# Kernel optimization log

Measured on AMD Instinct MI355X. Metric: run time of the kernel, lower is better.

## Reference

```python
"""Hybrid bidirectional encoder layer (Hymba-style parallel head groups).

Each layer: adaLN-modulated LayerNorm of the residual stream feeds ONE combined
input projection whose columns are partitioned between a bidirectional
multi-scale retention head group (RetNet, chunkwise-recurrent form, one scan per
direction) and a multi-head latent attention head group (DeepSeek-V3 MLA with
low-rank q / kv compression and a decoupled shared rotary key). The two groups'
outputs are concatenated and mapped by ONE output projection, gated by adaLN and
added to the residual with DeepNorm post-normalisation. A squared-ReLU MLP
sub-layer follows with the same adaLN + DeepNorm treatment.

Inputs:  x_prompt (BATCH, SEQ, D_MODEL), x_sample (DEC_BATCH, DEC_SEQ, D_MODEL),
         c_prompt (BATCH, D_MODEL), c_sample (DEC_BATCH, D_MODEL), weights stacked
         over a leading DEPTH axis.
Outputs: (y_prompt (BATCH, SEQ, D_MODEL), y_sample (DEC_BATCH, DEC_SEQ, D_MODEL)).
"""
import jax, jax.numpy as jnp
from jax import lax

D_MODEL = 1024
BATCH = 2
SEQ = 16384
DEPTH = 1
DEC_BATCH = 4
DEC_SEQ = 8192

D_MIX = D_MODEL
RET_HEADS = 4
RET_HEAD_DIM = 128
RET_WIDTH = RET_HEADS * RET_HEAD_DIM
MLA_HEADS = 4
MLA_NOPE_DIM = 128
MLA_ROPE_DIM = 64
MLA_QK_DIM = MLA_NOPE_DIM + MLA_ROPE_DIM
MLA_V_DIM = 128
MLA_WIDTH = MLA_HEADS * MLA_V_DIM
Q_LORA = 384
KV_LORA = 256
D_FF = 4 * D_MODEL
D_IN = 4 * RET_WIDTH + Q_LORA + KV_LORA + MLA_ROPE_DIM
IN_SPLITS = (RET_WIDTH, 2 * RET_WIDTH, 3 * RET_WIDTH, 4 * RET_WIDTH,
             4 * RET_WIDTH + Q_LORA, 4 * RET_WIDTH + Q_LORA + KV_LORA)
CHUNK = 128
Q_BLOCK = 128
ROPE_BASE = 10000.0
LN_EPS = 1e-5
RMS_EPS = 1e-6
DEEPNORM_ALPHA = float((2 * DEPTH) ** 0.25)
DEEPNORM_BETA = float((8 * DEPTH) ** -0.25)
N_MOD = 6
MLA_SCALE = float(MLA_QK_DIM ** -0.5)


def layer_norm_plain(x):
    xf = x.astype(jnp.float32)
    mu = jnp.mean(xf, -1, keepdims=True)
    var = jnp.mean(jnp.square(xf - mu), -1, keepdims=True)
    return ((xf - mu) * lax.rsqrt(var + LN_EPS)).astype(x.dtype)


def layer_norm_affine(x, w, b):
    xf = x.astype(jnp.float32)
    mu = jnp.mean(xf, -1, keepdims=True)
    var = jnp.mean(jnp.square(xf - mu), -1, keepdims=True)
    return ((xf - mu) * lax.rsqrt(var + LN_EPS) * w + b).astype(x.dtype)


def rms_norm(x, w):
    xf = x.astype(jnp.float32)
    y = xf * lax.rsqrt(jnp.mean(xf * xf, -1, keepdims=True) + RMS_EPS)
    return (y * w).astype(x.dtype)


def apply_rotary(x):
    S, d = x.shape[1], x.shape[-1]
    inv = ROPE_BASE ** (-jnp.arange(0, d, 2, dtype=jnp.float32) / d)
    ang = jnp.arange(S, dtype=jnp.float32)[:, None] * inv[None, :]
    cos = jnp.cos(ang)[:, None, :]
    sin = jnp.sin(ang)[:, None, :]
    xf = x.astype(jnp.float32)
    x1, x2 = xf[..., : d // 2], xf[..., d // 2:]
    return jnp.concatenate([x1 * cos - x2 * sin, x1 * sin + x2 * cos], -1).astype(x.dtype)


def retention_chunkwise(q, k, v, log_gamma, include_diag):
    """Causal retention sum_{m<=n (or m<n)} gamma^(n-m) (q_n.k_m) v_m, chunkwise-recurrent.
    q, k: (B, S, H, dk); v: (B, S, H, dv); log_gamma: (H,) negative. Returns (B, S, H, dv) f32."""
    B, S, H, dk = q.shape
    dv = v.shape[-1]
    n = S // CHUNK
    idx = jnp.arange(CHUNK, dtype=jnp.float32)
    rel = idx[:, None] - idx[None, :]
    mask = (rel >= 0) if include_diag else (rel > 0)
    decay_in = jnp.where(mask[None], jnp.exp(log_gamma[:, None, None] * jnp.maximum(rel, 0.0)[None]), 0.0)
    decay_q = jnp.exp(log_gamma[:, None] * (idx[None, :] + 1.0))
    decay_k = jnp.exp(log_gamma[:, None] * (CHUNK - 1.0 - idx[None, :]))
    decay_chunk = jnp.exp(log_gamma * CHUNK)

    def chunks(t):
        return t.astype(jnp.float32).reshape(B, n, CHUNK, H, t.shape[-1]).transpose(1, 0, 3, 2, 4)

    def step(state, inp):
        qi, ki, vi = inp
        s = jnp.einsum('bhid,bhjd->bhij', qi, ki) * decay_in[None]
        inner = jnp.einsum('bhij,bhje->bhie', s, vi)
        cross = jnp.einsum('bhid,bhde->bhie', qi, state) * decay_q[None, :, :, None]
        new_state = state * decay_chunk[None, :, None, None] + jnp.einsum(
            'bhjd,bhje->bhde', ki * decay_k[None, :, :, None], vi)
        return new_state, inner + cross

    state0 = jnp.zeros((B, H, dk, dv), jnp.float32)
    _, out = lax.scan(step, state0, (chunks(q), chunks(k), chunks(v)))
    return out.transpose(1, 0, 3, 2, 4).reshape(B, S, H, dv)


def bidirectional_retention(q, k, v, log_gamma_f, log_gamma_b):
    fwd = retention_chunkwise(q, k, v, log_gamma_f, True)
    bwd = retention_chunkwise(q[:, ::-1], k[:, ::-1], v[:, ::-1], log_gamma_b, False)[:, ::-1]
    return fwd + bwd


def head_group_norm(y, w):
    B, S, H, dv = y.shape
    mu = jnp.mean(y, -1, keepdims=True)
    var = jnp.mean(jnp.square(y - mu), -1, keepdims=True)
    return ((y - mu) * lax.rsqrt(var + LN_EPS)).reshape(B, S, H * dv) * w


def latent_attention(c_q, c_kv, k_rope, q_norm_w, w_uq, kv_norm_w, w_ukv):
    """Bidirectional MLA. c_q: (B,S,Q_LORA), c_kv: (B,S,KV_LORA), k_rope: (B,S,MLA_ROPE_DIM)."""
    B, S, _ = c_q.shape
    q = (rms_norm(c_q, q_norm_w) @ w_uq).reshape(B, S, MLA_HEADS, MLA_QK_DIM)
    q = jnp.concatenate([q[..., :MLA_NOPE_DIM], apply_rotary(q[..., MLA_NOPE_DIM:])], -1) * MLA_SCALE
    kv = (rms_norm(c_kv, kv_norm_w) @ w_ukv).reshape(B, S, MLA_HEADS, MLA_NOPE_DIM + MLA_V_DIM)
    k_nope, v = kv[..., :MLA_NOPE_DIM], kv[..., MLA_NOPE_DIM:]
    k_pe = jnp.broadcast_to(apply_rotary(k_rope[:, :, None, :]), (B, S, MLA_HEADS, MLA_ROPE_DIM))
    k = jnp.concatenate([k_nope, k_pe], -1)
    nq = S // Q_BLOCK
    qb = q.reshape(B, nq, Q_BLOCK, MLA_HEADS, MLA_QK_DIM).transpose(1, 0, 2, 3, 4)

    def attend(q_blk):
        s = jnp.einsum('bqhd,bkhd->bhqk', q_blk, k).astype(jnp.float32)
        p = jax.nn.softmax(s, axis=-1).astype(v.dtype)
        return jnp.einsum('bhqk,bkhd->bqhd', p, v)

    o = lax.map(attend, qb)
    return o.transpose(1, 0, 2, 3, 4).reshape(B, S, MLA_WIDTH)


def encoder_layer(x, c, w_ada, b_ada, w_in, ret_decay_f, ret_decay_b, ret_gn_w,
                  q_norm_w, w_uq, kv_norm_w, w_ukv, w_o, ln1_w, ln1_b,
                  w_up, w_down, ln2_w, ln2_b):
    B, S, _ = x.shape
    mod = (jax.nn.silu(c) @ w_ada + b_ada)[:, None, :]
    sh1, sc1, g1, sh2, sc2, g2 = jnp.split(mod, N_MOD, axis=-1)

    h = layer_norm_plain(x) * (1.0 + sc1) + sh1
    r_q, r_k, r_v, r_g, c_q, c_kv, k_rope = jnp.split(h @ w_in, IN_SPLITS, axis=-1)
    heads = lambda t: t.reshape(B, S, RET_HEADS, RET_HEAD_DIM)
    rq = apply_rotary(heads(r_q))
    rk = apply_rotary(heads(r_k)) * (RET_HEAD_DIM ** -0.5)
    lg_f = jax.nn.log_sigmoid(ret_decay_f.astype(jnp.float32))
    lg_b = jax.nn.log_sigmoid(ret_decay_b.astype(jnp.float32))
    ret = bidirectional_retention(rq, rk, heads(r_v), lg_f, lg_b)
    ret = (jax.nn.silu(r_g) * head_group_norm(ret, ret_gn_w)).astype(x.dtype)
    att = latent_attention(c_q, c_kv, k_rope, q_norm_w, w_uq, kv_norm_w, w_ukv)
    mix = jnp.concatenate([ret, att], -1) @ w_o
    x = layer_norm_affine(DEEPNORM_ALPHA * x + g1 * mix, ln1_w, ln1_b)

    h = layer_norm_plain(x) * (1.0 + sc2) + sh2
    ff = jnp.square(jax.nn.relu(h @ w_up)) @ w_down
    return layer_norm_affine(DEEPNORM_ALPHA * x + g2 * ff, ln2_w, ln2_b)


def encoder_trunk(x, c, w_ada, b_ada, w_in, ret_decay_f, ret_decay_b, ret_gn_w,
                  q_norm_w, w_uq, kv_norm_w, w_ukv, w_o, ln1_w, ln1_b,
                  w_up, w_down, ln2_w, ln2_b):
    for l in range(DEPTH):
        x = encoder_layer(x, c, w_ada[l], b_ada[l], w_in[l], ret_decay_f[l], ret_decay_b[l],
                          ret_gn_w[l], q_norm_w[l], w_uq[l], kv_norm_w[l], w_ukv[l], w_o[l],
                          ln1_w[l], ln1_b[l], w_up[l], w_down[l], ln2_w[l], ln2_b[l])
    return x


def setup_inputs(seed: int = 0) -> dict:
    key = jax.random.key(seed)
    ks = jax.random.split(key, 24)
    nrm = lambda k, shape, s: jax.random.normal(k, shape, jnp.float32) * s
    L = DEPTH
    hidx = jnp.arange(RET_HEADS, dtype=jnp.float32)
    dec_f = jnp.log(2.0 ** (5.0 + hidx) - 1.0)
    dec_b = jnp.log(2.0 ** (5.5 + hidx) - 1.0)
    return {
        "x_prompt": nrm(ks[0], (BATCH, SEQ, D_MODEL), 1.0),
        "x_sample": nrm(ks[1], (DEC_BATCH, DEC_SEQ, D_MODEL), 1.0),
        "c_prompt": nrm(ks[2], (BATCH, D_MODEL), 1.0),
        "c_sample": nrm(ks[3], (DEC_BATCH, D_MODEL), 1.0),
        "w_ada": nrm(ks[4], (L, D_MODEL, N_MOD * D_MODEL), D_MODEL ** -0.5),
        "b_ada": nrm(ks[5], (L, N_MOD * D_MODEL), 0.01),
        "w_in": nrm(ks[6], (L, D_MODEL, D_IN), D_MODEL ** -0.5),
        "ret_decay_f": dec_f + nrm(ks[7], (L, RET_HEADS), 0.01),
        "ret_decay_b": dec_b + nrm(ks[8], (L, RET_HEADS), 0.01),
        "ret_gn_w": 1.0 + nrm(ks[9], (L, RET_WIDTH), 0.01),
        "q_norm_w": 1.0 + nrm(ks[10], (L, Q_LORA), 0.01),
        "w_uq": nrm(ks[11], (L, Q_LORA, MLA_HEADS * MLA_QK_DIM), Q_LORA ** -0.5),
        "kv_norm_w": 1.0 + nrm(ks[12], (L, KV_LORA), 0.01),
        "w_ukv": nrm(ks[13], (L, KV_LORA, MLA_HEADS * (MLA_NOPE_DIM + MLA_V_DIM)), KV_LORA ** -0.5),
        "w_o": nrm(ks[14], (L, D_MIX, D_MODEL), (D_MIX ** -0.5) * DEEPNORM_BETA),
        "ln1_w": 1.0 + nrm(ks[15], (L, D_MODEL), 0.01),
        "ln1_b": nrm(ks[16], (L, D_MODEL), 0.01),
        "w_up": nrm(ks[17], (L, D_MODEL, D_FF), D_MODEL ** -0.5),
        "w_down": nrm(ks[18], (L, D_FF, D_MODEL), (D_FF ** -0.5) * DEEPNORM_BETA),
        "ln2_w": 1.0 + nrm(ks[19], (L, D_MODEL), 0.01),
        "ln2_b": nrm(ks[20], (L, D_MODEL), 0.01),
    }


def reference(x_prompt, x_sample, c_prompt, c_sample, w_ada, b_ada, w_in, ret_decay_f,
              ret_decay_b, ret_gn_w, q_norm_w, w_uq, kv_norm_w, w_ukv, w_o, ln1_w, ln1_b,
              w_up, w_down, ln2_w, ln2_b):
    y_prompt = encoder_trunk(x_prompt, c_prompt, w_ada, b_ada, w_in, ret_decay_f, ret_decay_b,
                             ret_gn_w, q_norm_w, w_uq, kv_norm_w, w_ukv, w_o, ln1_w, ln1_b,
                             w_up, w_down, ln2_w, ln2_b)
    y_sample = encoder_trunk(x_sample, c_sample, w_ada, b_ada, w_in, ret_decay_f, ret_decay_b,
                             ret_gn_w, q_norm_w, w_uq, kv_norm_w, w_ukv, w_o, ln1_w, ln1_b,
                             w_up, w_down, ln2_w, ln2_b)
    return (y_prompt, y_sample)
```

## Files before the change

### kernel.hip

```cpp
#include <hip/hip_runtime.h>
#include <hip/hip_cooperative_groups.h>
#include <cstdio>
#include <cstdint>
namespace cg = cooperative_groups;

#define LAS __attribute__((address_space(3)))
typedef unsigned short bf16_t;
typedef short bf16x8 __attribute__((ext_vector_type(8)));
typedef short s16x4 __attribute__((ext_vector_type(4)));
typedef float f32x4 __attribute__((ext_vector_type(4)));
typedef float f32x16 __attribute__((ext_vector_type(16)));
typedef unsigned u32x4 __attribute__((ext_vector_type(4)));
typedef unsigned u32x2 __attribute__((ext_vector_type(2)));

constexpr int DM = 1024, NTOK = 65536, NIN = 2816, FF = 4096, NMOD = 6144;
constexpr float LN_EPS = 1e-5f, RMS_EPS = 1e-6f;
constexpr float DN_ALPHA = 1.189207115002721f;
constexpr size_t MiB = 1u << 20;
constexpr size_t WS_WIN = 0;
constexpr size_t WS_WUQ = 6 * MiB;
constexpr size_t WS_WUKV = 7 * MiB;
constexpr size_t WS_WO = 8 * MiB;
constexpr size_t WS_WUP = 10 * MiB;
constexpr size_t WS_WDN = 18 * MiB;
constexpr size_t WS_COS64 = 26 * MiB, WS_SIN64 = 30 * MiB;
constexpr size_t WS_COS32 = 34 * MiB, WS_SIN32 = 36 * MiB;
constexpr size_t WS_MOD = 38 * MiB;
constexpr size_t WS_RSTDQ = 38 * MiB + 512 * 1024, WS_RSTDKV = 39 * MiB;
constexpr size_t WS_XN = 40 * MiB;
constexpr size_t WS_R = 168 * MiB;
constexpr size_t WS_Q = 168 * MiB;
constexpr size_t WS_KV = 264 * MiB;
constexpr size_t WS_KPE = 392 * MiB;
constexpr size_t WS_H = 168 * MiB;
constexpr size_t WS_END = 424 * MiB;
constexpr size_t OUT_ST = 0, OUT_CB = 128 * MiB;

__device__ __forceinline__ int tok_seg(int t) { return t < 32768 ? (t >> 14) : 2 + ((t - 32768) >> 13); }
__device__ __forceinline__ int tok_pos(int t) { return t < 32768 ? (t & 16383) : (t & 8191); }
__device__ __forceinline__ unsigned f2bf(float f) { unsigned u = __builtin_bit_cast(unsigned, f); return (u + 0x7fffu + ((u >> 16) & 1u)) >> 16; }
__device__ __forceinline__ unsigned pk2(float lo, float hi) { return f2bf(lo) | (f2bf(hi) << 16); }
__device__ __forceinline__ float bf2f(unsigned short b) { return __builtin_bit_cast(float, (unsigned)b << 16); }
__device__ __forceinline__ float wave_sum(float v) {
#pragma unroll
    for (int o = 1; o < 64; o <<= 1) v += __shfl_xor(v, o);
    return v;
}

namespace pg8 {
constexpr int BM = 256, BK = 64, HALF = 128, HTB = HALF * BK * 2, STAGE_BYTES = 8 * HTB, NXCD = 8, WGM = 8;
__host__ __device__ __forceinline__ int lds_byte(int r, int c) { const int st = (r >> 4) * 2 + (c >> 5), rr = r & 15, cc = c & 31, ob = rr * 64 + cc * 2; return st * 1024 + (ob ^ (((ob >> 9) & 1) << 5)); }
__host__ __device__ __forceinline__ void stage_rc(int b, int& R, int& C) { const int st = b / 1024, sb = b % 1024, swz = sb ^ (((sb >> 9) & 1) << 5); R = (st >> 1) * 16 + swz / 64; C = (st & 1) * 32 + (swz % 64) / 2; }
__host__ __device__ __forceinline__ int perm32(int rho) { const int n = rho >> 4, i = rho & 15; return 8 * (i >> 2) + 4 * n + (i & 3); }
struct Unit { int pm, pn; };
struct Gemm { const bf16_t* A; const bf16_t* Bt; int M, N, K, lda; };
struct StaticOrder {
    int nM, nN, nwg, G, c;
    __host__ __device__ void init(int M, int N, int G_, int c_) { nM = M / BM; nN = N / BM; nwg = nM * nN; G = G_; c = c_; }
    __host__ __device__ bool next(int i, Unit& u) const {
        const long L = (long)i * G + c; if (L >= nwg) return false;
        int wgid = (int)L; { const int q = nwg / NXCD, r = nwg % NXCD, xcd = wgid % NXCD, off = wgid / NXCD; wgid = (xcd < r ? xcd * (q + 1) : r * (q + 1) + (xcd - r) * q) + off; }
        const int nig = WGM * nN, gid = wgid / nig, fm = gid * WGM, gsz = (nM - fm) < WGM ? (nM - fm) : WGM;
        u.pm = fm + ((wgid % nig) % gsz); u.pn = (wgid % nig) / gsz; return true;
    }
};

template <class Epi, bool ALIGN_EPI = true>
__device__ __forceinline__ void gemm_phase(LAS unsigned char* lds, const Gemm g, const StaticOrder& S, const Epi& E) {
    int tid = threadIdx.x; asm volatile("" : "+v"(tid));
    const int wid = __builtin_amdgcn_readfirstlane(tid >> 6), lane = tid & 63, wr = wid >> 2, wc = wid & 3, fr = lane & 15, fq = lane >> 4;
    int K = g.K, lda = g.lda; asm volatile("" : "+s"(K), "+s"(lda));
    const int nt = K / BK;
    unsigned voffA[2], voffB[2];
#pragma unroll
    for (int i = 0; i < 2; ++i) { int R, C; stage_rc(tid * 16 + i * 8192, R, C); const int Rb = Epi::PERM ? ((R & ~31) + perm32(R & 31)) : R;
        voffA[i] = (unsigned)(R * lda + C) * 2u; voffB[i] = (unsigned)(Rb * K + C) * 2u; }
    const size_t kstep = (size_t)(BK * 2);
    const size_t hstepA = (size_t)HALF * lda * 2, hstepB = (size_t)HALF * K * 2;
    const size_t tstepA = 2 * hstepA, tstepB = 2 * hstepB;
    const unsigned ldsw = (unsigned)wid * 1024u;
    const int aoff = lds_byte(wr * 64 + fr, fq * 8), boff = lds_byte(wc * 32 + fr, fq * 8);
// ... 290 lines not shown
#define SWRITE(b, i) do { *(bf16x8*)(V_lds + (b) * SHM_V + vst0) = sr_[i].vs0; *(bf16x8*)(V_lds + (b) * SHM_V + vst1) = sr_[i].vs1; const int kc = sc * 2; \
    *(bf16x8*)(K_lds + (b) * SHM_K + KSWZ(sr, kc)) = sr_[i].ks0; *(bf16x8*)(K_lds + (b) * SHM_K + KSWZ(32 + sr, kc)) = sr_[i].ks1; \
    *(bf16x8*)(R_lds + (b) * SHM_R + rst) = sr_[i].rs; } while (0)
#define SWAIT() asm volatile("s_waitcnt vmcnt(0)" ::: "memory")
#define RESC(a) do { if (__any((a) < 1.f)) { if (hi == 0) al_l[r32] = (a); asm volatile("s_waitcnt lgkmcnt(0)" ::: "memory"); \
    _Pragma("unroll") for (int d = 0; d < 4; ++d) _Pragma("unroll") for (int r = 0; r < 16; ++r) o[d][r] *= al_l[crow(r, hi)]; } } while (0)
    f32x16 pA0, pA1, pB0, pB1; float mnA, mnB, alA, alB; bf16x8 pa0, pa1, pa2, pa3; const int NT = seq / KVBLK;
    SLOAD(0, 0); SWAIT(); SWRITE(0, 0); __syncthreads();
    qkt(pA0, pA1, K_lds, R_lds, qr, qrl, r32, hi); partialSM(pA0, pA1, m_reg, mnA, alA, Cq, thr_raw);
    SLOAD(0, KVBLK);
    SWAIT(); SWRITE(1, 0); __syncthreads();
    for (int j = 1; j + 1 < NT; j += 2) {
        SBAR(); qkt(pB0, pB1, K_lds + SHM_K, R_lds + SHM_R, qr, qrl, r32, hi);
        finishSM(pA0, pA1, alA, l_reg, pa0, pa1, pa2, pa3); SBAR();
        SLOAD(0, (j + 1) * KVBLK); SBAR();
        pv_d0(o, vb0, pa0, pa1, pa2, pa3); partialSM(pB0, pB1, m_reg, mnB, alB, Cq, thr_raw);
        __syncthreads(); SWAIT(); SWRITE(0, 0);
        RESC(alB); __syncthreads();
        SBAR(); qkt(pA0, pA1, K_lds, R_lds, qr, qrl, r32, hi);
        finishSM(pB0, pB1, alB, l_reg, pa0, pa1, pa2, pa3); SBAR();
        SLOAD(0, (j + 2) * KVBLK); SBAR();
        pv_d0(o, vb0 + SHM_V, pa0, pa1, pa2, pa3); partialSM(pA0, pA1, m_reg, mnA, alA, Cq, thr_raw);
        __syncthreads(); SWAIT(); SWRITE(1, 0);
        RESC(alA); __syncthreads();
    }
    SBAR(); qkt(pB0, pB1, K_lds + SHM_K, R_lds + SHM_R, qr, qrl, r32, hi);
    finishSM(pA0, pA1, alA, l_reg, pa0, pa1, pa2, pa3); SBAR();
    pv_d0(o, vb0, pa0, pa1, pa2, pa3); partialSM(pB0, pB1, m_reg, mnB, alB, Cq, thr_raw);
    __syncthreads(); RESC(alB);
    finishSM(pB0, pB1, alB, l_reg, pa0, pa1, pa2, pa3); SBAR();
    pv_d0(o, vb0 + SHM_V, pa0, pa1, pa2, pa3);
    if (hi == 0) li_l[r32] = l_reg; asm volatile("s_waitcnt lgkmcnt(0)" ::: "memory");
    float rli[16];
#pragma unroll
    for (int r = 0; r < 16; ++r) rli[r] = __builtin_amdgcn_rcpf(li_l[crow(r, hi)]);
    bf16_t* Ow = Ob + (long)(wid * QBLK) * LDO;
#pragma unroll
    for (int r = 0; r < 16; ++r) { const int orow = crow(r, hi);
#pragma unroll
        for (int d0 = 0; d0 < 4; ++d0) Ow[(long)orow * LDO + d0 * 32 + r32] = (bf16_t)f2bf(o[d0][r] * rli[r]); }
    __syncthreads();
#undef SLOAD
#undef SWRITE
#undef SWAIT
#undef RESC
}
#undef SBAR
}

__device__ __forceinline__ int tbyte(int row, int col) { return row * 256 + ((((col >> 3) ^ row) & 15) << 4) + (col & 7) * 2; }
__device__ __forceinline__ bf16x8 lds_frag(const char* base, int row, int col) { return *reinterpret_cast<const bf16x8*>(base + tbyte(row, col)); }
#define MFMA16(a, b, c) __builtin_amdgcn_mfma_f32_16x16x32_bf16(a, b, c, 0, 0, 0)

struct Args {
    const float* in[21]; float* out; unsigned char* ws;
};

__global__ void __launch_bounds__(512) fwd_kernel(Args a) {
    extern __shared__ __attribute__((aligned(16))) unsigned char lds_raw[];
    cg::grid_group grid = cg::this_grid();
    char* lds = (char*)lds_raw;
    LAS unsigned char* lds3 = (LAS unsigned char*)lds_raw;
    const int tid = threadIdx.x, lane = tid & 63, wave = tid >> 6;
    const int G = gridDim.x, bx = blockIdx.x;
    const int gw = bx * 8 + wave, NGW = G * 8;
    unsigned char* ws = a.ws;
    const float *x_prompt = a.in[0], *x_sample = a.in[1], *c_prompt = a.in[2], *c_sample = a.in[3], *w_ada = a.in[4], *b_ada = a.in[5], *w_in = a.in[6],
                *ret_decay_f = a.in[7], *ret_decay_b = a.in[8], *ret_gn_w = a.in[9], *q_norm_w = a.in[10], *w_uq = a.in[11], *kv_norm_w = a.in[12], *w_ukv = a.in[13],
                *w_o = a.in[14], *ln1_w = a.in[15], *ln1_b = a.in[16], *w_up = a.in[17], *w_down = a.in[18], *ln2_w = a.in[19], *ln2_b = a.in[20];
    float* out = a.out;
    bf16_t *WinT = (bf16_t*)(ws + WS_WIN), *WuqT = (bf16_t*)(ws + WS_WUQ), *WukvT = (bf16_t*)(ws + WS_WUKV), *WoT = (bf16_t*)(ws + WS_WO), *WupT = (bf16_t*)(ws + WS_WUP), *WdnT = (bf16_t*)(ws + WS_WDN);
    float *cos64 = (float*)(ws + WS_COS64), *sin64 = (float*)(ws + WS_SIN64), *cos32 = (float*)(ws + WS_COS32), *sin32 = (float*)(ws + WS_SIN32);
    float *mod = (float*)(ws + WS_MOD), *rstdq = (float*)(ws + WS_RSTDQ), *rstdkv = (float*)(ws + WS_RSTDKV);
    bf16_t *XN = (bf16_t*)(ws + WS_XN), *MIX = XN;
    bf16_t *RQ = (bf16_t*)(ws + WS_R), *RK = RQ + (size_t)NTOK * 512, *RV = RK + (size_t)NTOK * 512, *RG = RV + (size_t)NTOK * 512;
    bf16_t *Qb = (bf16_t*)(ws + WS_Q), *KVb = (bf16_t*)(ws + WS_KV), *KPE = (bf16_t*)(ws + WS_KPE), *Hb = (bf16_t*)(ws + WS_H);
    bf16_t *ST = (bf16_t*)((unsigned char*)out + OUT_ST), *CB = (bf16_t*)((unsigned char*)out + OUT_CB);

    {
        float* scl = (float*)lds; float* part = (float*)(lds + 24576);
        for (int u = bx; u < 96; u += G) {
            for (int i = tid; i < 6144; i += 512) { const int b = i >> 10, k = i & 1023; const float c = b < 2 ? c_prompt[b * 1024 + k] : c_sample[(b - 2) * 1024 + k]; scl[i] = c / (1.f + __expf(-c)); }
            __syncthreads();
            const int col = u * 64 + lane; float acc[6] = {0.f, 0.f, 0.f, 0.f, 0.f, 0.f};
#pragma unroll 8
            for (int k = wave * 128; k < wave * 128 + 128; ++k) { const float w = w_ada[(size_t)k * NMOD + col];
#pragma unroll
                for (int b = 0; b < 6; ++b) acc[b] += scl[b * 1024 + k] * w; }
#pragma unroll
            for (int b = 0; b < 6; ++b) part[(wave * 6 + b) * 64 + lane] = acc[b];
            __syncthreads();
            if (tid < 384) { const int b = tid >> 6, l = tid & 63; float s = b_ada[u * 64 + l];
#pragma unroll
                for (int w = 0; w < 8; ++w) s += part[(w * 6 + b) * 64 + l];
                mod[b * NMOD + u * 64 + l] = s; }
            __syncthreads();
        }
        float* scr = (float*)(lds + wave * 16384);
        constexpr int I_IN = 16 * 88, I_UQ = 6 * 24, I_UKV = 4 * 32, I_O = 16 * 32, I_UP = 16 * 128, I_DN = 64 * 32;
        constexpr int NITEMS = I_IN + I_UQ + I_UKV + I_O + I_UP + I_DN;
        for (int it = gw; it < NITEMS; it += NGW) {
            int r = it, which; const float* W; const float* kscale = nullptr; bf16_t* WT; int K, ldw, ndest;
            if (r < I_IN) { which = 0; W = w_in; WT = WinT; K = 1024; ldw = 2752; ndest = 2816; }
            else if ((r -= I_IN) < I_UQ) { which = 1; W = w_uq; WT = WuqT; K = 384; ldw = 768; ndest = 768; kscale = q_norm_w; }
            else if ((r -= I_UQ) < I_UKV) { which = 2; W = w_ukv; WT = WukvT; K = 256; ldw = 1024; ndest = 1024; kscale = kv_norm_w; }
            else if ((r -= I_UKV) < I_O) { which = 2; W = w_o; WT = WoT; K = 1024; ldw = 1024; ndest = 1024; }
            else if ((r -= I_O) < I_UP) { which = 2; W = w_up; WT = WupT; K = 1024; ldw = 4096; ndest = 4096; }
            else { r -= I_UP; which = 2; W = w_down; WT = WdnT; K = 4096; ldw = 1024; ndest = 1024; }
            const int nblk = ndest / 32, kb = r / nblk, nb = r % nblk, k0 = 64 * kb, n0 = 32 * nb;
            const int nd = n0 + (lane & 31); int src;
            if (which == 0) { if (nd < 1024) { const int p = nd & 127; src = (nd & ~127) + (p >> 5) * 16 + (p & 15) + 64 * ((p >> 4) & 1); } else src = nd < 2752 ? nd : -1; }
            else if (which == 1) { if (nd < 512) src = (nd >> 7) * 192 + (nd & 127); else { const int q = nd - 512, bj = q >> 7, p = q & 127, wc = p >> 5, n = (p >> 4) & 1, rr = p & 15; src = (2 * bj + (wc >> 1)) * 192 + 128 + (wc & 1) * 16 + rr + 32 * n; } }
            else src = nd;
#pragma unroll 8
            for (int i = 0; i < 32; ++i) { const int kk = 2 * i + (lane >> 5); float v = 0.f;
                if (src >= 0) { v = W[(size_t)(k0 + kk) * ldw + src]; if (kscale) v *= kscale[k0 + kk]; }
                scr[kk * 33 + (lane & 31)] = v; }
            asm volatile("s_waitcnt lgkmcnt(0)" ::: "memory");
            const int c = lane & 7;
#pragma unroll
            for (int j = 0; j < 4; ++j) { const int n = (lane >> 3) + 8 * j; const float* s = scr + (8 * c) * 33 + n;
                u32x4 o; o.x = pk2(s[0 * 33], s[1 * 33]); o.y = pk2(s[2 * 33], s[3 * 33]); o.z = pk2(s[4 * 33], s[5 * 33]); o.w = pk2(s[6 * 33], s[7 * 33]);
                *(u32x4*)(WT + (size_t)(n0 + n) * K + k0 + 8 * c) = o; }
            asm volatile("s_waitcnt lgkmcnt(0)" ::: "memory");
        }
        for (int i = bx * 512 + tid; i < 16384 * 96; i += G * 512) {
            int pos, fi; float inv; float *cp, *sp;
            if (i < 16384 * 64) { pos = i >> 6; fi = i & 63; inv = exp2f(-(float)fi * (13.287712379549449f / 64.f)); cp = cos64 + i; sp = sin64 + i; }
            else { const int j = i - 16384 * 64; pos = j >> 5; fi = j & 31; inv = exp2f(-(float)fi * (13.287712379549449f / 32.f)); cp = cos32 + j; sp = sin32 + j; }
            const float ang = (float)pos * inv;
            double rev = (double)ang * 0.15915494309189535; rev -= rint(rev);
            const float rf = (float)rev;
            *cp = __builtin_amdgcn_cosf(rf); *sp = __builtin_amdgcn_sinf(rf);
        }
    }
    grid.sync();

    for (int m = gw; m < NTOK; m += NGW) {
        const float* xrow = m < 32768 ? x_prompt + (size_t)m * DM : x_sample + (size_t)(m - 32768) * DM;
        const float* md = mod + (size_t)tok_seg(m) * NMOD;
        const f32x4* xr = (const f32x4*)xrow + lane;
        f32x4 v[4]; float s = 0.f;
#pragma unroll
        for (int j = 0; j < 4; ++j) { v[j] = xr[64 * j]; s += (v[j].x + v[j].y) + (v[j].z + v[j].w); }
        const float mean = wave_sum(s) * (1.f / DM); float s2 = 0.f;
#pragma unroll
        for (int j = 0; j < 4; ++j) { v[j] = v[j] - mean; s2 += (v[j].x * v[j].x + v[j].y * v[j].y) + (v[j].z * v[j].z + v[j].w * v[j].w); }
        const float rstd = 1.f / sqrtf(wave_sum(s2) * (1.f / DM) + LN_EPS);
        u32x2* o8 = (u32x2*)(XN + (size_t)m * DM) + lane;
#pragma unroll
        for (int j = 0; j < 4; ++j) { const int c = 4 * lane + 256 * j; const f32x4 sh = *(const f32x4*)(md + c), sc = *(const f32x4*)(md + 1024 + c);
            const f32x4 h = v[j] * rstd * (sc + 1.f) + sh; o8[64 * j] = (u32x2){pk2(h.x, h.y), pk2(h.z, h.w)}; }
    }
    grid.sync();

    {
        pg8::Gemm g{XN, WinT, NTOK, 1024, DM, DM}; pg8::StaticOrder S; S.init(NTOK, 1024, G, bx);
        EpiRot E{RQ, RK, cos64, sin64};
        pg8::gemm_phase<EpiRot>(lds3, g, S, E);
    }
    {
        pg8::Gemm g{XN, WinT + (size_t)1024 * DM, NTOK, 1024, DM, DM}; pg8::StaticOrder S; S.init(NTOK, 1024, G, bx);
        EpiVG E{RV, RG};
        pg8::gemm_phase<EpiVG>(lds3, g, S, E);
    }
    {
        pg8::Gemm g{XN, WinT + (size_t)2048 * DM, NTOK, 768, DM, DM}; pg8::StaticOrder S; S.init(NTOK, 768, G, bx);
        EpiBf16<2> E{CB, 768, nullptr};
        pg8::gemm_phase<EpiBf16<2>>(lds3, g, S, E);
    }
    grid.sync();

    {
        char *KtF = lds, *KtB = lds + 32768, *Vt = lds + 65536;
        const int fr = lane & 15, fq = lane >> 4;
        for (int unit = bx; unit < 2048; unit += G) {
            const int c = unit >> 2, h = unit & 3; const size_t tok0 = (size_t)c * 128;
            const float l2f = -log2f(1.f + __expf(-ret_decay_f[h])), l2b = -log2f(1.f + __expf(-ret_decay_b[h]));
#pragma unroll
            for (int i = 0; i < 4; ++i) { const int p = tid + 512 * i, dch = p & 15, m = p >> 4;
                const bf16x8 kr = *reinterpret_cast<const bf16x8*>(RK + (tok0 + m) * 512 + h * 128 + dch * 8);
                const bf16x8 vr = *reinterpret_cast<const bf16x8*>(RV + (tok0 + m) * 512 + h * 128 + dch * 8);
                const float df = exp2f(l2f * (float)(127 - m)), db = exp2f(l2b * (float)m);
#pragma unroll
                for (int j = 0; j < 8; ++j) { const int d = dch * 8 + j; const float kf = bf2f((unsigned short)kr[j]);
                    *(bf16_t*)(KtF + tbyte(d, m)) = (bf16_t)f2bf(kf * df); *(bf16_t*)(KtB + tbyte(d, m)) = (bf16_t)f2bf(kf * db); *(bf16_t*)(Vt + tbyte(d, m)) = (bf16_t)vr[j]; } }
            __syncthreads();
            f32x4 af[8], ab[8];
#pragma unroll
            for (int n = 0; n < 8; ++n) { af[n] = (f32x4){0.f, 0.f, 0.f, 0.f}; ab[n] = (f32x4){0.f, 0.f, 0.f, 0.f}; }
#pragma unroll
            for (int ks = 0; ks < 4; ++ks) { const bf16x8 a_f = lds_frag(KtF, 16 * wave + fr, 32 * ks + 8 * fq), a_b = lds_frag(KtB, 16 * wave + fr, 32 * ks + 8 * fq);
#pragma unroll
                for (int n = 0; n < 8; ++n) { const bf16x8 b = lds_frag(Vt, 16 * n + fr, 32 * ks + 8 * fq); af[n] = MFMA16(a_f, b, af[n]); ab[n] = MFMA16(a_b, b, ab[n]); } }
            bf16_t* stf = ST + (size_t)(unit * 2) * 16384; bf16_t* stb = stf + 16384;
#pragma unroll
            for (int n = 0; n < 8; ++n) { const int e = 16 * n + fr, d = 16 * wave + 4 * fq;
                *(u32x2*)(stf + e * 128 + d) = (u32x2){pk2(af[n][0], af[n][1]), pk2(af[n][2], af[n][3])};
                *(u32x2*)(stb + e * 128 + d) = (u32x2){pk2(ab[n][0], ab[n][1]), pk2(ab[n][2], ab[n][3])}; }
            __syncthreads();
        }
    }
    grid.sync();

    for (int w = bx * 512 + tid; w < 48 * 8192; w += G * 512) {
        const int q = w >> 13, e2 = w & 8191, seg = q >> 3, h = (q >> 1) & 3, dir = q & 1;
        const int nch = seg < 2 ? 128 : 64, ch0 = seg < 2 ? seg * 128 : 256 + (seg - 2) * 64;
        const float lg2 = -log2f(1.f + __expf(-(dir ? ret_decay_b[h] : ret_decay_f[h]))); const float dec = exp2f(lg2 * 128.f);
        unsigned* base = (unsigned*)ST + ((size_t)(ch0 * 4 + h) * 2 + dir) * 8192 + e2;
        const long stride = dir ? -(long)(4 * 2 * 8192) : (long)(4 * 2 * 8192);
        unsigned* p = dir ? base + (size_t)(nch - 1) * (4 * 2 * 8192) : base;
        float s0 = 0.f, s1 = 0.f;
        for (int i = 0; i < nch; i += 4) {
            unsigned kv[4];
#pragma unroll
            for (int j = 0; j < 4; ++j) kv[j] = p[j * stride];
#pragma unroll
            for (int j = 0; j < 4; ++j) { p[j * stride] = pk2(s0, s1); s0 = s0 * dec + bf2f((unsigned short)(kv[j] & 0xffffu)); s1 = s1 * dec + bf2f((unsigned short)(kv[j] >> 16)); }
            p += 4 * stride;
        }
    }
    grid.sync();

    {
        char *Qs = lds, *Ks = lds + 32768, *Vt = lds + 65536, *Ps = lds + 98304;
        int tid_l = threadIdx.x; asm volatile("" : "+v"(tid_l));
        const int tid = tid_l, lane = tid & 63, wave = tid >> 6;
        const int fr = lane & 15, fq = lane >> 4;
        for (int unit = bx; unit < 2048; unit += G) {
            const int c = unit >> 2, h = unit & 3; const size_t tok0 = (size_t)c * 128;
            const float l2f = -log2f(1.f + __expf(-ret_decay_f[h])), l2b = -log2f(1.f + __expf(-ret_decay_b[h]));
#pragma unroll
            for (int i = 0; i < 4; ++i) { const int p = tid + 512 * i, ch = p & 15, r = p >> 4;
                const size_t go = (tok0 + r) * 512 + h * 128 + ch * 8;
                *(bf16x8*)(Qs + tbyte(r, ch * 8)) = *reinterpret_cast<const bf16x8*>(RQ + go);
                *(bf16x8*)(Ks + tbyte(r, ch * 8)) = *reinterpret_cast<const bf16x8*>(RK + go);
                const bf16x8 vr = *reinterpret_cast<const bf16x8*>(RV + go);
#pragma unroll
                for (int j = 0; j < 8; ++j) *(bf16_t*)(Vt + tbyte(ch * 8 + j, r)) = (bf16_t)vr[j]; }
            __syncthreads();
            bf16x8 aq[4];
#pragma unroll
            for (int ks = 0; ks < 4; ++ks) aq[ks] = lds_frag(Qs, 16 * wave + fr, 32 * ks + 8 * fq);
#pragma unroll 1
            for (int jm = 0; jm < 8; ++jm) { f32x4 s = (f32x4){0.f, 0.f, 0.f, 0.f};
#pragma unroll
                for (int ks = 0; ks < 4; ++ks) s = MFMA16(aq[ks], lds_frag(Ks, 16 * jm + fr, 32 * ks + 8 * fq), s);
                const int ml = 16 * jm + fr;
#pragma unroll
                for (int r = 0; r < 4; ++r) { const int nl = 16 * wave + 4 * fq + r, diff = nl - ml;
                    const float dv = diff >= 0 ? exp2f(l2f * (float)diff) : exp2f(l2b * (float)(-diff));
                    *(bf16_t*)(Ps + tbyte(nl, ml)) = (bf16_t)f2bf(s[r] * dv); } }
            asm volatile("s_waitcnt lgkmcnt(0)" ::: "memory");
            f32x4 o[8];
#pragma unroll
            for (int je = 0; je < 8; ++je) o[je] = (f32x4){0.f, 0.f, 0.f, 0.f};
#pragma unroll
            for (int ks = 0; ks < 4; ++ks) { const bf16x8 ap = lds_frag(Ps, 16 * wave + fr, 32 * ks + 8 * fq);
#pragma unroll
                for (int je = 0; je < 8; ++je) o[je] = MFMA16(ap, lds_frag(Vt, 16 * je + fr, 32 * ks + 8 * fq), o[je]);
                asm volatile("" ::: "memory"); }
            __syncthreads();
            { const bf16_t* stf = ST + (size_t)(unit * 2) * 16384; const bf16_t* stb = stf + 16384;
#pragma unroll
              for (int i = 0; i < 4; ++i) { const int p = tid + 512 * i, ch = p & 15, r = p >> 4;
                  *(bf16x8*)(Qs + tbyte(r, ch * 8)) = *reinterpret_cast<const bf16x8*>(stf + r * 128 + ch * 8);
                  *(bf16x8*)(Ks + tbyte(r, ch * 8)) = *reinterpret_cast<const bf16x8*>(stb + r * 128 + ch * 8); } }
            __syncthreads();
            float dqf[4], dqb[4];
#pragma unroll
            for (int r = 0; r < 4; ++r) { const int nl = 16 * wave + 4 * fq + r; dqf[r] = exp2f(l2f * (float)(nl + 1)); dqb[r] = exp2f(l2b * (float)(128 - nl)); }
#pragma unroll
            for (int je = 0; je < 8; ++je) { f32x4 xf = (f32x4){0.f, 0.f, 0.f, 0.f}, xb = (f32x4){0.f, 0.f, 0.f, 0.f};
#pragma unroll
                for (int ks = 0; ks < 4; ++ks) { xf = MFMA16(aq[ks], lds_frag(Qs, 16 * je + fr, 32 * ks + 8 * fq), xf); xb = MFMA16(aq[ks], lds_frag(Ks, 16 * je + fr, 32 * ks + 8 * fq), xb); }
#pragma unroll
                for (int r = 0; r < 4; ++r) o[je][r] += dqf[r] * xf[r] + dqb[r] * xb[r];
                asm volatile("" ::: "memory"); }
#pragma unroll
            for (int r = 0; r < 4; ++r) { float s = 0.f;
#pragma unroll
                for (int je = 0; je < 8; ++je) s += o[je][r];
                s += __shfl_xor(s, 1); s += __shfl_xor(s, 2); s += __shfl_xor(s, 4); s += __shfl_xor(s, 8);
                const float mean = s * (1.f / 128.f); float q = 0.f;
#pragma unroll
                for (int je = 0; je < 8; ++je) { const float d = o[je][r] - mean; q += d * d; }
                q += __shfl_xor(q, 1); q += __shfl_xor(q, 2); q += __shfl_xor(q, 4); q += __shfl_xor(q, 8);
                const float rstd = 1.f / sqrtf(q * (1.f / 128.f) + LN_EPS);
                const size_t t = tok0 + 16 * wave + 4 * fq + r;
#pragma unroll
                for (int je = 0; je < 8; ++je) { const int e = 16 * je + fr; const float gt = bf2f(RG[t * 512 + h * 128 + e]);
                    MIX[t * 1024 + h * 128 + e] = (bf16_t)f2bf((o[je][r] - mean) * rstd * ret_gn_w[h * 128 + e] * gt); } }
            __syncthreads();
        }
    }
    grid.sync();

    for (int m = gw; m < NTOK; m += NGW) {
        const bf16_t* row = CB + (size_t)m * 768;
        float sq = 0.f, skv = 0.f;
        if (lane < 48) { const bf16x8 v = *reinterpret_cast<const bf16x8*>(row + lane * 8);
#pragma unroll
            for (int j = 0; j < 8; ++j) { const float f = bf2f((unsigned short)v[j]); sq += f * f; } }
        if (lane < 32) { const bf16x8 v = *reinterpret_cast<const bf16x8*>(row + 384 + lane * 8);
#pragma unroll
            for (int j = 0; j < 8; ++j) { const float f = bf2f((unsigned short)v[j]); skv += f * f; } }
        sq = wave_sum(sq); skv = wave_sum(skv);
        if (lane == 0) { rstdq[m] = 1.f / sqrtf(sq * (1.f / 384.f) + RMS_EPS); rstdkv[m] = 1.f / sqrtf(skv * (1.f / 256.f) + RMS_EPS); }
        if (lane < 32) { const int pos = tok_pos(m); const float x1 = bf2f(row[640 + lane]), x2 = bf2f(row[672 + lane]);
            const float c = cos32[(size_t)pos * 32 + lane], s = sin32[(size_t)pos * 32 + lane];
            KPE[(size_t)m * 64 + lane] = (bf16_t)f2bf(x1 * c - x2 * s); KPE[(size_t)m * 64 + 32 + lane] = (bf16_t)f2bf(x1 * s + x2 * c); }
    }
    grid.sync();

    {
        pg8::Gemm g{CB, WuqT, NTOK, 512, 384, 768}; pg8::StaticOrder S; S.init(NTOK, 512, G, bx);
        EpiBf16<2> E{Qb, 768, nullptr};
        pg8::gemm_phase<EpiBf16<2>>(lds3, g, S, E);
    }
    {
        pg8::Gemm g{CB, WuqT + (size_t)512 * 384, NTOK, 256, 384, 768}; pg8::StaticOrder S; S.init(NTOK, 256, G, bx);
        EpiQR E{Qb, cos32, sin32};
        pg8::gemm_phase<EpiQR>(lds3, g, S, E);
    }
    {
        pg8::Gemm g{CB + 384, WukvT, NTOK, 1024, 256, 768}; pg8::StaticOrder S; S.init(NTOK, 1024, G, bx);
        EpiBf16<0> E{KVb, 1024, rstdkv};
        pg8::gemm_phase<EpiBf16<0>>(lds3, g, S, E);
    }
    grid.sync();

    {
        const int vcu = (G == 256) ? (bx & 7) * 32 + (bx >> 3) : bx;
        for (int U = vcu; U < 1024; U += G) {
            const int round = U >> 8, v = U & 255; int seg, h, qb, seq; size_t tok0;
            if (round < 2) { const int pair = v >> 5; seg = pair >> 2; h = pair & 3; qb = (v & 31) + 32 * round; seq = 16384; tok0 = (size_t)seg * 16384; }
            else { const int pair = (v >> 5) + 8 * (round - 2); seg = 2 + (pair >> 2); h = pair & 3; qb = v & 31; seq = 8192; tok0 = 32768 + (size_t)(seg - 2) * 8192; }
            const size_t q0 = tok0 + (size_t)qb * 256;
            att::attn_unit(Qb + q0 * 768 + h * 128, Qb + q0 * 768 + 512 + h * 64, rstdq + q0, KVb + tok0 * 1024 + h * 256, KVb + tok0 * 1024 + h * 256 + 128, KPE + tok0 * 64,
                           MIX + q0 * 1024 + 512 + h * 128, seq, lds);
        }
    }
    grid.sync();

    {
        pg8::Gemm g{MIX, WoT, NTOK, DM, DM, DM}; pg8::StaticOrder S; S.init(NTOK, DM, G, bx);
        EpiResid E{x_prompt, x_sample, out, mod + 2 * 1024, 0};
        pg8::gemm_phase<EpiResid>(lds3, g, S, E);
    }
    grid.sync();

    for (int m = gw; m < NTOK; m += NGW) {
        const float* md = mod + (size_t)tok_seg(m) * NMOD;
        f32x4* yr = (f32x4*)(out + (size_t)m * DM) + lane;
        f32x4 v[4]; float s = 0.f;
#pragma unroll
        for (int j = 0; j < 4; ++j) { v[j] = yr[64 * j]; s += (v[j].x + v[j].y) + (v[j].z + v[j].w); }
        float mean = wave_sum(s) * (1.f / DM); float s2 = 0.f;
#pragma unroll
        for (int j = 0; j < 4; ++j) { v[j] = v[j] - mean; s2 += (v[j].x * v[j].x + v[j].y * v[j].y) + (v[j].z * v[j].z + v[j].w * v[j].w); }
        float rstd = 1.f / sqrtf(wave_sum(s2) * (1.f / DM) + LN_EPS);
        s = 0.f;
#pragma unroll
        for (int j = 0; j < 4; ++j) { const int c = 4 * lane + 256 * j; v[j] = v[j] * rstd * *(const f32x4*)(ln1_w + c) + *(const f32x4*)(ln1_b + c); yr[64 * j] = v[j]; s += (v[j].x + v[j].y) + (v[j].z + v[j].w); }
        mean = wave_sum(s) * (1.f / DM); s2 = 0.f;
#pragma unroll
        for (int j = 0; j < 4; ++j) { v[j] = v[j] - mean; s2 += (v[j].x * v[j].x + v[j].y * v[j].y) + (v[j].z * v[j].z + v[j].w * v[j].w); }
        rstd = 1.f / sqrtf(wave_sum(s2) * (1.f / DM) + LN_EPS);
        u32x2* o8 = (u32x2*)(XN + (size_t)m * DM) + lane;
#pragma unroll
        for (int j = 0; j < 4; ++j) { const int c = 4 * lane + 256 * j; const f32x4 sh = *(const f32x4*)(md + 3072 + c), sc = *(const f32x4*)(md + 4096 + c);
            const f32x4 h = v[j] * rstd * (sc + 1.f) + sh; o8[64 * j] = (u32x2){pk2(h.x, h.y), pk2(h.z, h.w)}; }
    }
    grid.sync();

    for (int slab = 0; slab < 4; ++slab) {
        const int r0 = slab * 16384;
        {
            pg8::Gemm g{XN + (size_t)r0 * DM, WupT, 16384, FF, DM, DM}; pg8::StaticOrder S; S.init(16384, FF, G, bx);
            EpiBf16<1> E{Hb, FF, nullptr};
            pg8::gemm_phase<EpiBf16<1>>(lds3, g, S, E);
        }
        grid.sync();
        {
            pg8::Gemm g{Hb, WdnT, 16384, DM, FF, FF}; pg8::StaticOrder S; S.init(16384, DM, G, bx);
            EpiResid E{nullptr, nullptr, out, mod + 5 * 1024, r0};
            pg8::gemm_phase<EpiResid>(lds3, g, S, E);
        }
        grid.sync();
    }

    for (int m = gw; m < NTOK; m += NGW) {
        f32x4* yr = (f32x4*)(out + (size_t)m * DM) + lane;
        f32x4 v[4]; float s = 0.f;
#pragma unroll
        for (int j = 0; j < 4; ++j) { v[j] = yr[64 * j]; s += (v[j].x + v[j].y) + (v[j].z + v[j].w); }
        const float mean = wave_sum(s) * (1.f / DM); float s2 = 0.f;
#pragma unroll
        for (int j = 0; j < 4; ++j) { v[j] = v[j] - mean; s2 += (v[j].x * v[j].x + v[j].y * v[j].y) + (v[j].z * v[j].z + v[j].w * v[j].w); }
        const float rstd = 1.f / sqrtf(wave_sum(s2) * (1.f / DM) + LN_EPS);
#pragma unroll
        for (int j = 0; j < 4; ++j) { const int c = 4 * lane + 256 * j; yr[64 * j] = v[j] * rstd * *(const f32x4*)(ln2_w + c) + *(const f32x4*)(ln2_b + c); }
    }
}

extern "C" void kernel_launch(void* const* d_in, const int* in_sizes, int n_in, void* d_out, int out_size, void* d_ws, size_t ws_size, hipStream_t stream) {
    constexpr int LDS_BYTES = 147456;
    static int grid = 0;
    if (grid == 0) {
        if (n_in != 21 || out_size != NTOK * DM || ws_size < WS_END) { fprintf(stderr, "kernel_launch: unexpected shapes (n_in %d out %d ws %zu)\n", n_in, out_size, ws_size); grid = -1; return; }
        int dev = 0, cus = 0, per_cu = 0;
        (void)hipGetDevice(&dev);
        (void)hipDeviceGetAttribute(&cus, hipDeviceAttributeMultiprocessorCount, dev);
        (void)hipFuncSetAttribute((const void*)fwd_kernel, hipFuncAttributeMaxDynamicSharedMemorySize, LDS_BYTES);
        (void)hipOccupancyMaxActiveBlocksPerMultiprocessor(&per_cu, (const void*)fwd_kernel, 512, LDS_BYTES);
        if (per_cu < 1) per_cu = 1;
        grid = cus * per_cu;
    }
    if (grid < 0) return;
    Args a{};
    for (int i = 0; i < 21; ++i) a.in[i] = (const float*)d_in[i];
    a.out = (float*)d_out; a.ws = (unsigned char*)d_ws;
    void* args[] = {&a};
    hipError_t e = hipLaunchCooperativeKernel((const void*)fwd_kernel, dim3(grid), dim3(512), args, LDS_BYTES, stream);
    if (e != hipSuccess) fprintf(stderr, "cooperative launch failed: %s (grid %d)\n", hipGetErrorString(e), grid);
}
```

Measured before the change: 5.257 ms.

## Replace cooperative grid.sync with hierarchical per-XCD atomic barrier

Replaces most grid-wide cooperative syncs with a custom two-level barrier: blocks first arrive on a per-XCD counter, then one leader per XCD arrives on a top-level counter, each on its own cache line. The aim is to cut the latency and cross-die contention of the grid barrier across the many phase boundaries. It also adds REPM-controlled phase repetition loops for profiling, which are off by default, plus a memset of the barrier area before each launch. Risks are barrier-correctness issues such as memory ordering and the spin-timeout escape, and one extra small memset per call.

After: 4.910 ms. -6.6%, faster.

```diff
diff --git a/kernel.hip b/kernel.hip
--- a/kernel.hip
+++ b/kernel.hip
@@ -27,6 +27,7 @@
 constexpr size_t WS_COS32 = 34 * MiB, WS_SIN32 = 36 * MiB;
 constexpr size_t WS_MOD = 38 * MiB;
 constexpr size_t WS_RSTDQ = 38 * MiB + 512 * 1024, WS_RSTDKV = 39 * MiB;
+constexpr size_t WS_BAR = 39 * MiB + 512 * 1024;
 constexpr size_t WS_XN = 40 * MiB;
 constexpr size_t WS_R = 168 * MiB;
 constexpr size_t WS_Q = 168 * MiB;
@@ -423,6 +424,72 @@
 __device__ __forceinline__ bf16x8 lds_frag(const char* base, int row, int col) { return *reinterpret_cast<const bf16x8*>(base + tbyte(row, col)); }
 #define MFMA16(a, b, c) __builtin_amdgcn_mfma_f32_16x16x32_bf16(a, b, c, 0, 0, 0)
 
+
+#define XB_TMO      128
+#define XB_XCNT(j)  (256  + 64 * (j))
+#define XB_XSUB(j)  (1280 + 64 * (j))
+#define XB_XGEN(j)  (2304 + 64 * (j))
+#define XB_TOP      3328
+#define XB_TOPGEN   3392
+#define XCD_BAR_WORDS 3456
+#define XB_SPIN_CAP (1u << 18)
+__device__ __forceinline__ unsigned xb_ld(unsigned* p)              { return __hip_atomic_load(p, __ATOMIC_RELAXED, __HIP_MEMORY_SCOPE_AGENT); }
+__device__ __forceinline__ unsigned xb_add(unsigned* p, unsigned v) { return __hip_atomic_fetch_add(p, v, __ATOMIC_RELAXED, __HIP_MEMORY_SCOPE_AGENT); }
+__device__ __forceinline__ unsigned xb_xcc_id() { return (unsigned)__builtin_amdgcn_s_getreg((3 << 11) | 20) & 0xFu; }
+#define XB_SPIN(cond, bar) do { unsigned _sp = 0; while (cond) { __builtin_amdgcn_s_sleep(1); \
+    if ((++_sp & 255u) == 0u) { if (xb_ld(&(bar)[XB_TMO])) break; if (_sp > XB_SPIN_CAP) { atomicAdd(&(bar)[XB_TMO], 1u); break; } } } } while (0)
+struct XcdBarrier { unsigned* bar; unsigned x; volatile LAS unsigned* st; };
+__device__ __forceinline__ XcdBarrier xcd_barrier_post(unsigned* bar, volatile LAS unsigned* st) {
+    XcdBarrier b; b.bar = bar; b.x = xb_xcc_id(); b.st = st;
+    if (threadIdx.x == 0) (void)xb_add(&bar[XB_XCNT(b.x)], 1u);
+    return b;
+}
+__device__ __forceinline__ void xcd_barrier_complete(unsigned* bar, unsigned x, unsigned& nloc, unsigned& nx) {
+    const unsigned G = gridDim.x * gridDim.y * gridDim.z;
+    unsigned sum, cnt, mine, sp = 0u;
+    for (;;) {
+        sum = 0u; cnt = 0u; mine = 0u;
+#pragma unroll
+        for (unsigned j = 0; j < 16; ++j) { const unsigned c = xb_ld(&bar[XB_XCNT(j)]); sum += c; cnt += (c > 0u) ? 1u : 0u; mine = (j == x) ? c : mine; }
+        if (sum == G) break;
+        __builtin_amdgcn_s_sleep(1);
+        if ((++sp & 255u) == 0u) { if (xb_ld(&bar[XB_TMO])) break; if (sp > XB_SPIN_CAP) { atomicAdd(&bar[XB_TMO], 1u); break; } }
+    }
+    nloc = mine > 0u ? mine : 1u; nx = cnt > 0u ? cnt : 1u;
+}
+__device__ __forceinline__ void xcd_barrier(const XcdBarrier& b) {
+    asm volatile("s_waitcnt vmcnt(0)" ::: "memory");
+    __syncthreads();
+    if (threadIdx.x == 0) {
+        unsigned* bar = b.bar;
+        __builtin_amdgcn_s_waitcnt(0);
+        unsigned nloc = b.st[0], nx = b.st[1];
+        if (nloc == 0u) { xcd_barrier_complete(bar, b.x, nloc, nx); b.st[0] = nloc; b.st[1] = nx; }
+        const unsigned old = xb_add(&bar[XB_XSUB(b.x)], 1u);
+        const unsigned gen = old / nloc;
+        if (old + 1u == (gen + 1u) * nloc) {
+            __builtin_amdgcn_fence(__ATOMIC_RELEASE, "agent");
+            asm volatile("s_waitcnt vmcnt(0)" ::: "memory");
+            const unsigned og = xb_add(&bar[XB_TOP], 1u);
+            const unsigned tg = og / nx;
+            if (og + 1u == (tg + 1u) * nx) xb_add(&bar[XB_TOPGEN], 1u);
+            else XB_SPIN(xb_ld(&bar[XB_TOPGEN]) == tg, bar);
+            __builtin_amdgcn_fence(__ATOMIC_ACQUIRE, "agent");
+            xb_add(&bar[XB_XGEN(b.x)], 1u);
+            asm volatile("s_waitcnt vmcnt(0)" ::: "memory");
+        } else {
+            XB_SPIN(xb_ld(&bar[XB_XGEN(b.x)]) == gen, bar);
+            __builtin_amdgcn_fence(__ATOMIC_ACQUIRE, "agent");
+            asm volatile("s_waitcnt vmcnt(0)" ::: "memory");
+        }
+    }
+    __syncthreads();
+}
+
+#ifndef REPM
+#define REPM 0
+#endif
+#define REPS(b) (((REPM >> (b)) & 1) ? 2 : 1)
 struct Args {
     const float* in[21]; float* out; unsigned char* ws;
 };
@@ -447,8 +514,13 @@
     bf16_t *RQ = (bf16_t*)(ws + WS_R), *RK = RQ + (size_t)NTOK * 512, *RV = RK + (size_t)NTOK * 512, *RG = RV + (size_t)NTOK * 512;
     bf16_t *Qb = (bf16_t*)(ws + WS_Q), *KVb = (bf16_t*)(ws + WS_KV), *KPE = (bf16_t*)(ws + WS_KPE), *Hb = (bf16_t*)(ws + WS_H);
     bf16_t *ST = (bf16_t*)((unsigned char*)out + OUT_ST), *CB = (bf16_t*)((unsigned char*)out + OUT_CB);
-
-    {
+    volatile LAS unsigned* bst = (volatile LAS unsigned*)(lds3 + 139264);
+    if (tid < 2) bst[tid] = 0u;
+    __syncthreads();
+    const XcdBarrier xbar = xcd_barrier_post((unsigned*)(ws + WS_BAR), bst);
+#define GSYNC() xcd_barrier(xbar)
+
+    for (int rep = 0; rep < REPS(0); ++rep) {
         float* scl = (float*)lds; float* part = (float*)(lds + 24576);
         for (int u = bx; u < 96; u += G) {
             for (int i = tid; i < 6144; i += 512) { const int b = i >> 10, k = i & 1023; const float c = b < 2 ? c_prompt[b * 1024 + k] : c_sample[(b - 2) * 1024 + k]; scl[i] = c / (1.f + __expf(-c)); }
@@ -507,6 +579,7 @@
     }
     grid.sync();
 
+    for (int rep = 0; rep < REPS(1); ++rep)
     for (int m = gw; m < NTOK; m += NGW) {
         const float* xrow = m < 32768 ? x_prompt + (size_t)m * DM : x_sample + (size_t)(m - 32768) * DM;
         const float* md = mod + (size_t)tok_seg(m) * NMOD;
@@ -523,8 +596,9 @@
         for (int j = 0; j < 4; ++j) { const int c = 4 * lane + 256 * j; const f32x4 sh = *(const f32x4*)(md + c), sc = *(const f32x4*)(md + 1024 + c);
             const f32x4 h = v[j] * rstd * (sc + 1.f) + sh; o8[64 * j] = (u32x2){pk2(h.x, h.y), pk2(h.z, h.w)}; }
     }
-    grid.sync();
-
+    GSYNC();
+
+    for (int rep = 0; rep < REPS(2); ++rep) {
     {
         pg8::Gemm g{XN, WinT, NTOK, 1024, DM, DM}; pg8::StaticOrder S; S.init(NTOK, 1024, G, bx);
         EpiRot E{RQ, RK, cos64, sin64};
@@ -540,11 +614,13 @@
         EpiBf16<2> E{CB, 768, nullptr};
         pg8::gemm_phase<EpiBf16<2>>(lds3, g, S, E);
     }
-    grid.sync();
+    }
+    GSYNC();
 
     {
         char *KtF = lds, *KtB = lds + 32768, *Vt = lds + 65536;
         const int fr = lane & 15, fq = lane >> 4;
+        for (int rep = 0; rep < REPS(3); ++rep)
         for (int unit = bx; unit < 2048; unit += G) {
             const int c = unit >> 2, h = unit & 3; const size_t tok0 = (size_t)c * 128;
             const float l2f = -log2f(1.f + __expf(-ret_decay_f[h])), l2b = -log2f(1.f + __expf(-ret_decay_b[h]));
@@ -572,7 +648,7 @@
             __syncthreads();
         }
     }
-    grid.sync();
+    GSYNC();
 
     for (int w = bx * 512 + tid; w < 48 * 8192; w += G * 512) {
         const int q = w >> 13, e2 = w & 8191, seg = q >> 3, h = (q >> 1) & 3, dir = q & 1;
@@ -591,13 +667,14 @@
             p += 4 * stride;
         }
     }
-    grid.sync();
+    GSYNC();
 
     {
         char *Qs = lds, *Ks = lds + 32768, *Vt = lds + 65536, *Ps = lds + 98304;
         int tid_l = threadIdx.x; asm volatile("" : "+v"(tid_l));
         const int tid = tid_l, lane = tid & 63, wave = tid >> 6;
         const int fr = lane & 15, fq = lane >> 4;
+        for (int rep = 0; rep < REPS(5); ++rep)
         for (int unit = bx; unit < 2048; unit += G) {
             const int c = unit >> 2, h = unit & 3; const size_t tok0 = (size_t)c * 128;
             const float l2f = -log2f(1.f + __expf(-ret_decay_f[h])), l2b = -log2f(1.f + __expf(-ret_decay_b[h]));
@@ -665,8 +742,9 @@
             __syncthreads();
         }
     }
-    grid.sync();
-
+    GSYNC();
+
+    for (int rep = 0; rep < REPS(6); ++rep)
     for (int m = gw; m < NTOK; m += NGW) {
         const bf16_t* row = CB + (size_t)m * 768;
         float sq = 0.f, skv = 0.f;
@@ -682,7 +760,7 @@
             const float c = cos32[(size_t)pos * 32 + lane], s = sin32[(size_t)pos * 32 + lane];
             KPE[(size_t)m * 64 + lane] = (bf16_t)f2bf(x1 * c - x2 * s); KPE[(size_t)m * 64 + 32 + lane] = (bf16_t)f2bf(x1 * s + x2 * c); }
     }
-    grid.sync();
+    GSYNC();
 
     {
         pg8::Gemm g{CB, WuqT, NTOK, 512, 384, 768}; pg8::StaticOrder S; S.init(NTOK, 512, G, bx);
@@ -699,10 +777,11 @@
         EpiBf16<0> E{KVb, 1024, rstdkv};
         pg8::gemm_phase<EpiBf16<0>>(lds3, g, S, E);
     }
-    grid.sync();
+    GSYNC();
 
     {
         const int vcu = (G == 256) ? (bx & 7) * 32 + (bx >> 3) : bx;
+        for (int rep = 0; rep < REPS(8); ++rep)
         for (int U = vcu; U < 1024; U += G) {
             const int round = U >> 8, v = U & 255; int seg, h, qb, seq; size_t tok0;
             if (round < 2) { const int pair = v >> 5; seg = pair >> 2; h = pair & 3; qb = (v & 31) + 32 * round; seq = 16384; tok0 = (size_t)seg * 16384; }
@@ -712,14 +791,14 @@
                            MIX + q0 * 1024 + 512 + h * 128, seq, lds);
         }
     }
-    grid.sync();
-
-    {
+    GSYNC();
+
+    for (int rep = 0; rep < REPS(9); ++rep) {
         pg8::Gemm g{MIX, WoT, NTOK, DM, DM, DM}; pg8::StaticOrder S; S.init(NTOK, DM, G, bx);
         EpiResid E{x_prompt, x_sample, out, mod + 2 * 1024, 0};
         pg8::gemm_phase<EpiResid>(lds3, g, S, E);
     }
-    grid.sync();
+    GSYNC();
 
     for (int m = gw; m < NTOK; m += NGW) {
         const float* md = mod + (size_t)tok_seg(m) * NMOD;
@@ -743,22 +822,22 @@
         for (int j = 0; j < 4; ++j) { const int c = 4 * lane + 256 * j; const f32x4 sh = *(const f32x4*)(md + 3072 + c), sc = *(const f32x4*)(md + 4096 + c);
             const f32x4 h = v[j] * rstd * (sc + 1.f) + sh; o8[64 * j] = (u32x2){pk2(h.x, h.y), pk2(h.z, h.w)}; }
     }
-    grid.sync();
+    GSYNC();
 
     for (int slab = 0; slab < 4; ++slab) {
         const int r0 = slab * 16384;
-        {
+        for (int rep = 0; rep < REPS(11); ++rep) {
             pg8::Gemm g{XN + (size_t)r0 * DM, WupT, 16384, FF, DM, DM}; pg8::StaticOrder S; S.init(16384, FF, G, bx);
             EpiBf16<1> E{Hb, FF, nullptr};
             pg8::gemm_phase<EpiBf16<1>>(lds3, g, S, E);
         }
-        grid.sync();
+        GSYNC();
         {
             pg8::Gemm g{Hb, WdnT, 16384, DM, FF, FF}; pg8::StaticOrder S; S.init(16384, DM, G, bx);
             EpiResid E{nullptr, nullptr, out, mod + 5 * 1024, r0};
             pg8::gemm_phase<EpiResid>(lds3, g, S, E);
         }
-        grid.sync();
+        GSYNC();
     }
 
     for (int m = gw; m < NTOK; m += NGW) {
@@ -789,6 +868,7 @@
         grid = cus * per_cu;
     }
     if (grid < 0) return;
+    (void)hipMemsetAsync((unsigned char*)d_ws + WS_BAR, 0, XCD_BAR_WORDS * 4, stream);
     Args a{};
     for (int i = 0; i < 21; ++i) a.in[i] = (const float*)d_in[i];
     a.out = (float*)d_out; a.ws = (unsigned char*)d_ws;
```
